# Kernel tuning notes

Hardware: AMD Instinct MI355X
Metric: run time of the kernel (lower is better)

The kernel has to match this reference:

```python
"""Hybrid bidirectional encoder trunk (parallel head groups, Hymba-style) applied to two request groups
with shared weights.

Inputs:
  x_prompt (BATCH, SEQ, D_MODEL), x_sample (DEC_BATCH, DEC_SEQ, D_MODEL)
  meta_tokens (N_META, D_MODEL) prepended to every sequence, dropped from outputs.
Each of DEPTH layers:
  h += 0.5 * SwiGLU1(RMSNorm(h))                                   (macaron half-step)
  u  = RMSNorm(h) @ w_in   -> [q | k | v | conv_B | conv_C | conv_h]
  attention head group: GQA, per-head RMS q/k norm, 2-D axial rotary, bidirectional, 128-query blocks
  conv head group: B * dwconv3_centred(C * h)
  h += concat(per-head RMSNorm(attn), per-group RMSNorm(conv)) @ w_out
  h += 0.5 * SwiGLU2(RMSNorm(h))                                   (macaron half-step)
Final RMSNorm. Outputs: y_prompt (BATCH, SEQ, D_MODEL), y_sample (DEC_BATCH, DEC_SEQ, D_MODEL).
"""
import jax, jax.numpy as jnp
from jax import lax

D_MODEL = 1024
BATCH = 4
SEQ = 4096
DEPTH = 4
DEC_BATCH = 8
DEC_SEQ = 8192

N_META = 16
GRID_W = 64
HEAD_DIM = 64
ATTN_WIDTH = 512
N_Q_HEADS = ATTN_WIDTH // HEAD_DIM
N_KV_HEADS = 2
KV_GROUP = N_Q_HEADS // N_KV_HEADS
KV_WIDTH = N_KV_HEADS * HEAD_DIM
CONV_WIDTH = D_MODEL - ATTN_WIDTH
CONV_GROUPS = CONV_WIDTH // HEAD_DIM
D_FF = 2816
Q_BLOCK = 128
ROPE_THETA = 10000.0
ROPE_PAIRS_AXIS = HEAD_DIM // 4
EPS = 1e-6
IN_WIDTH = ATTN_WIDTH + 2 * KV_WIDTH + 3 * CONV_WIDTH
SPLIT_POINTS = (ATTN_WIDTH,
                ATTN_WIDTH + KV_WIDTH,
                ATTN_WIDTH + 2 * KV_WIDTH,
                ATTN_WIDTH + 2 * KV_WIDTH + CONV_WIDTH,
                ATTN_WIDTH + 2 * KV_WIDTH + 2 * CONV_WIDTH)


def rms_norm(x, g):
    xf = x.astype(jnp.float32)
    y = xf * lax.rsqrt(jnp.mean(xf * xf, axis=-1, keepdims=True) + EPS)
    return (y * g.astype(jnp.float32)).astype(x.dtype)


def group_rms_norm(x, g, n_groups):
    b, l, w = x.shape
    xf = x.astype(jnp.float32).reshape(b, l, n_groups, w // n_groups)
    y = xf * lax.rsqrt(jnp.mean(xf * xf, axis=-1, keepdims=True) + EPS)
    return (y.reshape(b, l, w) * g.astype(jnp.float32)).astype(x.dtype)


def swiglu(x, w_gate, w_up, w_down):
    return (jax.nn.silu(x @ w_gate) * (x @ w_up)) @ w_down


def rope_tables(n_tokens):
    rows = n_tokens // GRID_W
    row = jnp.repeat(jnp.arange(rows, dtype=jnp.float32), GRID_W)
    col = jnp.tile(jnp.arange(GRID_W, dtype=jnp.float32), rows)
    row = jnp.concatenate([jnp.zeros((N_META,), jnp.float32), row])
    col = jnp.concatenate([jnp.zeros((N_META,), jnp.float32), col])
    freqs = ROPE_THETA ** (-jnp.arange(ROPE_PAIRS_AXIS, dtype=jnp.float32) / ROPE_PAIRS_AXIS)
    ang = jnp.concatenate([row[:, None] * freqs, col[:, None] * freqs], axis=-1)
    return jnp.cos(ang), jnp.sin(ang)


def apply_rope(x, cos, sin):
    b, l, h, d = x.shape
    xf = x.astype(jnp.float32).reshape(b, l, h, d // 2, 2)
    x0, x1 = xf[..., 0], xf[..., 1]
    c = cos[None, :, None, :]
    s = sin[None, :, None, :]
    out = jnp.stack([x0 * c - x1 * s, x0 * s + x1 * c], axis=-1)
    return out.reshape(b, l, h, d).astype(x.dtype)


def attend(qb, k, v):
    s = jnp.einsum("bqhgd,bkhd->bhgqk", qb, k, preferred_element_type=jnp.float32)
    p = jax.nn.softmax(s * (HEAD_DIM ** -0.5), axis=-1).astype(v.dtype)
    return jnp.einsum("bhgqk,bkhd->bqhgd", p, v)


def attention_group(a_q, a_k, a_v, q_gain, k_gain, cos, sin):
    b, l, _ = a_q.shape
    q = rms_norm(a_q.reshape(b, l, N_Q_HEADS, HEAD_DIM), q_gain)
    k = rms_norm(a_k.reshape(b, l, N_KV_HEADS, HEAD_DIM), k_gain)
    v = a_v.reshape(b, l, N_KV_HEADS, HEAD_DIM)
    q = apply_rope(q, cos, sin).reshape(b, l, N_KV_HEADS, KV_GROUP, HEAD_DIM)
    k = apply_rope(k, cos, sin)
    o_meta = attend(q[:, :N_META], k, v).reshape(b, N_META, ATTN_WIDTH)
    n = l - N_META
    n_blk = n // Q_BLOCK
    q_blocks = q[:, N_META:].reshape(b, n_blk, Q_BLOCK, N_KV_HEADS, KV_GROUP, HEAD_DIM)
    q_blocks = jnp.moveaxis(q_blocks, 1, 0)
    o = lax.map(lambda qb: attend(qb, k, v), q_blocks)
    o = jnp.moveaxis(o, 0, 1).reshape(b, n, ATTN_WIDTH)
    return jnp.concatenate([o_meta, o], axis=1)


def conv_group(c_b, c_c, c_h, w, bias):
    u = c_c * c_h
    up = jnp.pad(u, ((0, 0), (1, 1), (0, 0)))
    y = up[:, :-2] * w[0] + up[:, 1:-1] * w[1] + up[:, 2:] * w[2] + bias
    return c_b * y


def trunk(x, meta_tokens, ffn1_norm, ffn1_w_gate, ffn1_w_up, ffn1_w_down, mix_norm, w_in,
          q_norm, k_norm, conv_w, conv_b, attn_out_norm, conv_out_norm, w_out,
          ffn2_norm, ffn2_w_gate, ffn2_w_up, ffn2_w_down, final_norm):
    b, n, d = x.shape
    meta = jnp.broadcast_to(meta_tokens[None].astype(x.dtype), (b, N_META, d))
    h = jnp.concatenate([meta, x], axis=1)
    cos, sin = rope_tables(n)
    for l in range(DEPTH):
        h = h + 0.5 * swiglu(rms_norm(h, ffn1_norm[l]), ffn1_w_gate[l], ffn1_w_up[l], ffn1_w_down[l])
        u = rms_norm(h, mix_norm[l]) @ w_in[l]
        a_q, a_k, a_v, c_b, c_c, c_h = jnp.split(u, SPLIT_POINTS, axis=-1)
        y_att = attention_group(a_q, a_k, a_v, q_norm[l], k_norm[l], cos, sin)
        y_conv = conv_group(c_b, c_c, c_h, conv_w[l], conv_b[l])
        y_att = group_rms_norm(y_att, attn_out_norm[l], N_Q_HEADS)
        y_conv = group_rms_norm(y_conv, conv_out_norm[l], CONV_GROUPS)
        h = h + jnp.concatenate([y_att, y_conv], axis=-1) @ w_out[l]
        h = h + 0.5 * swiglu(rms_norm(h, ffn2_norm[l]), ffn2_w_gate[l], ffn2_w_up[l], ffn2_w_down[l])
    return rms_norm(h[:, N_META:], final_norm)


def setup_inputs(seed: int = 0) -> dict:
    key = jax.random.key(seed)
    ks = jax.random.split(key, 24)
    f32 = jnp.float32

    def nrm(k, shape, scale):
        return jax.random.normal(k, shape, f32) * scale

    def gain(k, shape):
        return 1.0 + 0.01 * jax.random.normal(k, shape, f32)

    return {
        "x_prompt": nrm(ks[0], (BATCH, SEQ, D_MODEL), 1.0),
        "x_sample": nrm(ks[1], (DEC_BATCH, DEC_SEQ, D_MODEL), 1.0),
        "meta_tokens": nrm(ks[2], (N_META, D_MODEL), 1.0),
        "ffn1_norm": gain(ks[3], (DEPTH, D_MODEL)),
        "ffn1_w_gate": nrm(ks[4], (DEPTH, D_MODEL, D_FF), D_MODEL ** -0.5),
        "ffn1_w_up": nrm(ks[5], (DEPTH, D_MODEL, D_FF), D_MODEL ** -0.5),
        "ffn1_w_down": nrm(ks[6], (DEPTH, D_FF, D_MODEL), D_FF ** -0.5),
        "mix_norm": gain(ks[7], (DEPTH, D_MODEL)),
        "w_in": nrm(ks[8], (DEPTH, D_MODEL, IN_WIDTH), D_MODEL ** -0.5),
        "q_norm": gain(ks[9], (DEPTH, HEAD_DIM)),
        "k_norm": gain(ks[10], (DEPTH, HEAD_DIM)),
        "conv_w": nrm(ks[11], (DEPTH, 3, CONV_WIDTH), 3 ** -0.5),
        "conv_b": nrm(ks[12], (DEPTH, CONV_WIDTH), 0.01),
        "attn_out_norm": gain(ks[13], (DEPTH, ATTN_WIDTH)),
        "conv_out_norm": gain(ks[14], (DEPTH, CONV_WIDTH)),
        "w_out": nrm(ks[15], (DEPTH, D_MODEL, D_MODEL), D_MODEL ** -0.5),
        "ffn2_norm": gain(ks[16], (DEPTH, D_MODEL)),
        "ffn2_w_gate": nrm(ks[17], (DEPTH, D_MODEL, D_FF), D_MODEL ** -0.5),
        "ffn2_w_up": nrm(ks[18], (DEPTH, D_MODEL, D_FF), D_MODEL ** -0.5),
        "ffn2_w_down": nrm(ks[19], (DEPTH, D_FF, D_MODEL), D_FF ** -0.5),
        "final_norm": gain(ks[20], (D_MODEL,)),
    }


def reference(x_prompt, x_sample, meta_tokens, ffn1_norm, ffn1_w_gate, ffn1_w_up, ffn1_w_down,
              mix_norm, w_in, q_norm, k_norm, conv_w, conv_b, attn_out_norm, conv_out_norm, w_out,
              ffn2_norm, ffn2_w_gate, ffn2_w_up, ffn2_w_down, final_norm):
    y_prompt = trunk(x_prompt, meta_tokens, ffn1_norm, ffn1_w_gate, ffn1_w_up, ffn1_w_down,
                     mix_norm, w_in, q_norm, k_norm, conv_w, conv_b, attn_out_norm, conv_out_norm,
                     w_out, ffn2_norm, ffn2_w_gate, ffn2_w_up, ffn2_w_down, final_norm)
    y_sample = trunk(x_sample, meta_tokens, ffn1_norm, ffn1_w_gate, ffn1_w_up, ffn1_w_down,
                     mix_norm, w_in, q_norm, k_norm, conv_w, conv_b, attn_out_norm, conv_out_norm,
                     w_out, ffn2_norm, ffn2_w_gate, ffn2_w_up, ffn2_w_down, final_norm)
    return (y_prompt, y_sample)
```

## Files before the change

### kernel.hip

```cpp
#include <hip/hip_runtime.h>
#include <hip/hip_cooperative_groups.h>
#include <hip/hip_bf16.h>
#include <cstdio>
#include <cstdint>
#include <cmath>
namespace cg = cooperative_groups;
namespace pg8 {
#define PG8_LAS __attribute__((address_space(3)))
typedef unsigned short bf16_t;
typedef short bf16x8 __attribute__((ext_vector_type(8)));
typedef float f32x4 __attribute__((ext_vector_type(4)));
typedef unsigned u32x4 __attribute__((ext_vector_type(4)));
constexpr int BM = 256, BK = 64, HALF = 128, HTB = HALF * BK * 2  , STAGE_BYTES = 8 * HTB, NXCD = 8, WGM = 8;

__host__ __device__ __forceinline__ int lds_byte(int r, int c) { const int st = (r >> 4) * 2 + (c >> 5), rr = r & 15, cc = c & 31, ob = rr * 64 + cc * 2; return st * 1024 + (ob ^ (((ob >> 9) & 1) << 5)); }
__host__ __device__ __forceinline__ void stage_rc(int b, int& R, int& C) { const int st = b / 1024, sb = b % 1024, swz = sb ^ (((sb >> 9) & 1) << 5); R = (st >> 1) * 16 + swz / 64; C = (st & 1) * 32 + (swz % 64) / 2; }
__host__ __device__ __forceinline__ int perm32(int rho) { const int n = rho >> 4, i = rho & 15; return 8 * (i >> 2) + 4 * n + (i & 3); }

struct Unit { int pm, pn; };
struct Gemm { const bf16_t* A; const bf16_t* Bt; int M, N, K; };

struct StaticOrder {
    int nM, nN, nwg, G, c;
    __host__ __device__ void init(int M, int N, int G_, int c_) { nM = M / BM; nN = N / BM; nwg = nM * nN; G = G_; c = c_; }
// ... 296 lines not shown
  kf[6]=*(const __attribute__((address_space(3))) bf16x8*)(kp+6144); kf[7]=*(const __attribute__((address_space(3))) bf16x8*)(kp+6656);
}
__device__ __forceinline__ void kload2(bf16x8*kf,lds_cptr kp,int j){ kf[2*j]=*(const __attribute__((address_space(3))) bf16x8*)(kp+j*2048); kf[2*j+1]=*(const __attribute__((address_space(3))) bf16x8*)(kp+j*2048+512); }
__device__ __forceinline__ s16x4 vtr(lds_cptr p){ return __builtin_bit_cast(s16x4,__builtin_amdgcn_ds_read_tr16_b64_v4i16((__attribute__((address_space(3))) v4i16_t*)p)); }
__device__ __forceinline__ float rowmax(const f32x16&p0,const f32x16&p1){
  float a=max3f(p0[0],p0[1],p1[0]),b=max3f(p0[2],p0[3],p1[1]);a=max3f(a,p1[2],p1[3]);
  #pragma unroll
  for(int r=4;r<16;r+=4){a=max3f(a,p0[r],p0[r+1]);b=max3f(b,p0[r+2],p0[r+3]);a=max3f(a,p1[r],p1[r+1]);b=max3f(b,p1[r+2],p1[r+3]);}
  const float m=max2f(a,b);
  auto rr=__builtin_amdgcn_permlane32_swap(__float_as_uint(m),__float_as_uint(m),false,false);
  return max2f(__uint_as_float(rr[0]),__uint_as_float(rr[1]));
}
__device__ __forceinline__ void pv(f32x16*o,int vb,bf16x8 pa0,bf16x8 pa1,bf16x8 pa2,bf16x8 pa3){
  #pragma unroll
  for(int d0=0;d0<2;++d0){s16x4 lo[4],hi[4];
    #pragma unroll
    for(int ks=0;ks<4;++ks){
      asm volatile("ds_read_b64_tr_b16 %0,%1 offset:%c2":"=&v"(lo[ks]):"v"(vb),"i"(d0*4096+ks*1024):"memory");
      asm volatile("ds_read_b64_tr_b16 %0,%1 offset:%c2":"=&v"(hi[ks]):"v"(vb),"i"(d0*4096+ks*1024+512):"memory");}
    asm volatile("s_waitcnt lgkmcnt(0)":::"memory");SBAR();
    #define PK(k) (bf16x8){lo[k][0],lo[k][1],lo[k][2],lo[k][3],hi[k][0],hi[k][1],hi[k][2],hi[k][3]}
    o[d0]=__builtin_amdgcn_mfma_f32_32x32x16_bf16(pa0,PK(0),o[d0],0,0,0);
    o[d0]=__builtin_amdgcn_mfma_f32_32x32x16_bf16(pa1,PK(1),o[d0],0,0,0);
    o[d0]=__builtin_amdgcn_mfma_f32_32x32x16_bf16(pa2,PK(2),o[d0],0,0,0);
    o[d0]=__builtin_amdgcn_mfma_f32_32x32x16_bf16(pa3,PK(3),o[d0],0,0,0);
    #undef PK
  }
}

template<int THRL> __device__ __forceinline__ void attn_unit(long qrow0,int is_meta,long kvbase,int NR,long metarow,int h,const bf16*Q,const bf16*__restrict__ K,const bf16*__restrict__ V,bf16*O,char*shm){
  int tid_=threadIdx.x; asm volatile("":"+v"(tid_)); const int tid=tid_,lane=tid&63,r32=lane&31,hi=lane>>5; const int wid=__builtin_amdgcn_readfirstlane(tid>>6);
  const long qrow_l=is_meta?(metarow+(long)(r32&15)):(qrow0+wid*QBLK+r32);
  const int h_l=is_meta?(h+2*(wid&1)+(r32>>4)):h;
  const bf16*Qw=Q+qrow_l*QP+h_l*D;
  const bf16*Kh=K+(h>>2)*D,*Vh=V+(h>>2)*D;
  const unsigned lds0=(unsigned)(uintptr_t)shm;
  float*wsf=(float*)(shm+LDS_WS)+wid*64;
  const bf16*ksrc=Kh+(long)lane*KP+wid*8;
  const bf16*vsrc=Vh+(long)(16*(wid&3)+(lane>>2))*KP+(wid>>2)*32+(lane&3)*8;
  #define TROW(t) (kvbase+(long)(t)*KVBLK)
  const unsigned kdst=lds0+LDS_K+wid*1024, vdst=lds0+LDS_V+wid*1024;
  #define DMA_K(t,slot) glds16(ksrc+TROW(t)*KP,(unsigned)__builtin_amdgcn_readfirstlane(kdst+(slot)))
  #define DMA_V(t,slot) glds16(vsrc+TROW(t)*KP,(unsigned)__builtin_amdgcn_readfirstlane(vdst+(slot)))
  const int vb0=(int)(lds0+LDS_V)+((lane>>4)&1)*32+(lane&3)*8+(4*hi+((lane&15)>>2))*64;
  const char*Kbase=shm+LDS_K; bf16x8 kf[8];
  const lds_cptr shm3=(lds_cptr)shm; const lds_cptr kp0=shm3+LDS_K+hi*1024+r32*16; const lds_cptr vp0=shm3+LDS_V+((lane>>4)&1)*32+(lane&3)*8+(4*hi+((lane&15)>>2))*64;
  const int NT=NR+2;
  DMA_K(0,0);DMA_V(0,0);DMA_K(1,SLOTB);
  bf16x8 qr[4];
  #pragma unroll
  for(int d0=0;d0<4;++d0)qr[d0]=*reinterpret_cast<const bf16x8*>(&Qw[d0*16+hi*8]);
  float mhat=0.f,l_reg=0.f;f32x16 o[2];o[0]=f32x16{};o[1]=f32x16{};f32x16 negm=f32x16{};asm volatile("":"+v"(negm));
  #define CMASK(P0,P1,t) do{ mmask(P0,P1,(t)>=NT-2,(t)==NT-1); }while(0)
  bool resc=false;
  #define START(P0,P1) do{ const float rm=rowmax(P0,P1); resc=false; \
    { const float dl=rm; mhat=fadd_s(mhat,dl); \
      _Pragma("unroll") for(int r=0;r<16;++r){P0[r]=fsub_s(P0[r],dl);P1[r]=fsub_s(P1[r],dl);} \
      _Pragma("unroll") for(int r=0;r<16;++r)negm[r]=-mhat; asm volatile("":"+v"(negm)); } \
    _Pragma("unroll") for(int r=0;r<16;++r)P0[r]=__builtin_amdgcn_exp2f(P0[r]); }while(0)
  #define RESC() do{ if(resc){ asm volatile("s_waitcnt lgkmcnt(0)":::"memory"); \
      _Pragma("unroll") for(int d_=0;d_<2;++d_) _Pragma("unroll") for(int r=0;r<16;++r)o[d_][r]*=wsf[crow(r,hi)]; } }while(0)
  f32x16 pA0,pA1,pB0,pB1;
  int sl_prev=0,sl_cur=0,sl_next=SLOTB;
  #define ROT() do{sl_prev=sl_cur;sl_cur=sl_next;sl_next=(sl_next==(NSLOT-1)*SLOTB)?0:sl_next+SLOTB;}while(0)
  DMA_K(2,2*SLOTB);
  WAIT_BAR(3);
  qkt(pA0,pA1,Kbase,qr,negm,r32,hi);asm volatile("s_nop 15\n\ts_nop 7":"+v"(pA0),"+v"(pA1));
  START(pA0,pA1);
  _Pragma("unroll") for(int r=0;r<16;++r)pA1[r]=__builtin_amdgcn_exp2f(pA1[r]);
  WAIT_BAR(0);
  DMA_K(3,0);DMA_V(1,SLOTB);
  ROT();
  kload8(kf,kp0+sl_cur);
  WAIT_BAR(2);
  s16x4 vlo[8],vhi[8]; u32x4 pw0,pw1,pw2,pw3;
  #define PKW(P,B) cvtpk_s(P[B],P[B+1])
  #define PAF(k) __builtin_bit_cast(bf16x8,pw##k)
  #define VFR(i) (bf16x8){vlo[i][0],vlo[i][1],vlo[i][2],vlo[i][3],vhi[i][0],vhi[i][1],vhi[i][2],vhi[i][3]}
  #define PIN(x) asm volatile("":"+v"(x))
  #define MX3(a,b,c) __builtin_fmaxf(__builtin_fmaxf((a),(b)),(c))
  #define GAPA(MF,A0,A1,A2,A3,W0,W1,PW) do{ MF; sacc+=A0; sacc+=A1; sacc+=A2; sacc+=A3; PIN(sacc); W0; W1; PIN(PW); SBAR(); }while(0)
  #define EX(v) __builtin_amdgcn_exp2f(v)
  #define GAPB(MF,X,B) do{ MF; X[B]=EX(X[B]); X[B+1]=EX(X[B+1]); X[B+2]=EX(X[B+2]); X[B+3]=EX(X[B+3]); PIN(X); SBAR(); }while(0)
  #define VRD(i) do{ vlo[i]=vtr(vp_+(((i)>>2)*4096+((i)&3)*1024)); vhi[i]=vtr(vp_+(((i)>>2)*4096+((i)&3)*1024+512)); }while(0)
  #define KRD(G,j) do{ if(G){ kload2(kf,kp0+sl_next,j); SBAR(); } }while(0)
  #define STEP(C0,C1,P0,P1,t,GK,GV,GL) do{ SBAR(); \
    const lds_cptr vp_=vp0+sl_prev; \
    VRD(0); SBAR(); float sacc=(P0[0]+P0[1]); \
    GAPA(C0=__builtin_amdgcn_mfma_f32_32x32x16_bf16(kf[0],qr[0],negm,0,0,0), P0[2],P0[3],P0[4],P0[5],     pw0[0]=PKW(P0,0), pw0[1]=PKW(P0,2), pw0); \
    VRD(4); SBAR(); GAPA(C1=__builtin_amdgcn_mfma_f32_32x32x16_bf16(kf[1],qr[0],negm,0,0,0), P0[6],P0[7],P0[8],P0[9],     pw0[2]=PKW(P0,4), pw0[3]=PKW(P0,6), pw0); \
    VRD(1); SBAR(); GAPA(C0=__builtin_amdgcn_mfma_f32_32x32x16_bf16(kf[2],qr[1],C0,0,0,0),   P0[10],P0[11],P0[12],P0[13], pw1[0]=PKW(P0,8), pw1[1]=PKW(P0,10), pw1); \
    VRD(5); SBAR(); GAPA(C1=__builtin_amdgcn_mfma_f32_32x32x16_bf16(kf[3],qr[1],C1,0,0,0),   P0[14],P0[15],P1[0],P1[1],   pw1[2]=PKW(P0,12),pw1[3]=PKW(P0,14), pw1); \
    VRD(2); SBAR(); GAPA(C0=__builtin_amdgcn_mfma_f32_32x32x16_bf16(kf[4],qr[2],C0,0,0,0),   P1[2],P1[3],P1[4],P1[5],     pw2[0]=PKW(P1,0), pw2[1]=PKW(P1,2), pw2); \
    VRD(6); SBAR(); GAPA(C1=__builtin_amdgcn_mfma_f32_32x32x16_bf16(kf[5],qr[2],C1,0,0,0),   P1[6],P1[7],P1[8],P1[9],     pw2[2]=PKW(P1,4), pw2[3]=PKW(P1,6), pw2); \
    VRD(3); SBAR(); GAPA(C0=__builtin_amdgcn_mfma_f32_32x32x16_bf16(kf[6],qr[3],C0,0,0,0),   P1[10],P1[11],P1[12],P1[13], pw3[0]=PKW(P1,8), pw3[1]=PKW(P1,10), pw3); \
    VRD(7); SBAR(); GAPA(C1=__builtin_amdgcn_mfma_f32_32x32x16_bf16(kf[7],qr[3],C1,0,0,0),   P1[14],P1[15],0.f,0.f,       pw3[2]=PKW(P1,12),pw3[3]=PKW(P1,14), pw3); \
    l_reg+=sacc; \
    if(GK){DMA_K((t)+3,sl_cur);} if(GV){DMA_V((t)+1,sl_next);} \
    CMASK(C0,C1,t); \
    { float a=MX3(C0[0],C0[1],C1[0]),b=MX3(C0[2],C0[3],C1[1]); a=MX3(a,C1[2],C1[3]); \
      _Pragma("unroll") for(int r=4;r<16;r+=4){a=MX3(a,C0[r],C0[r+1]);b=MX3(b,C0[r+2],C0[r+3]);a=MX3(a,C1[r],C1[r+1]);b=MX3(b,C1[r+2],C1[r+3]);} \
      float rm=__builtin_fmaxf(a,b); { auto rr=__builtin_amdgcn_permlane32_swap(__float_as_uint(rm),__float_as_uint(rm),false,false); rm=__builtin_fmaxf(__uint_as_float(rr[0]),__uint_as_float(rr[1])); } \
      resc=false; \
      if(__builtin_expect(__any(rm>(float)THRL),0)){ const float dl=__builtin_fmaxf(rm,0.f); mhat+=dl; \
        _Pragma("unroll") for(int r=0;r<16;++r){C0[r]-=dl;C1[r]-=dl;} \
        _Pragma("unroll") for(int r=0;r<16;++r)negm[r]=-mhat; asm volatile("":"+v"(negm)); \
        const float f=__builtin_amdgcn_exp2f(-dl); l_reg*=f; if(hi==0)wsf[r32]=f; resc=true; } } \
    SBAR(); \
    GAPB(o[0]=__builtin_amdgcn_mfma_f32_32x32x16_bf16(PAF(0),VFR(0),o[0],0,0,0), C0,0); \
    GAPB(o[1]=__builtin_amdgcn_mfma_f32_32x32x16_bf16(PAF(0),VFR(4),o[1],0,0,0), C0,4); \
    KRD(GL,0); GAPB(o[0]=__builtin_amdgcn_mfma_f32_32x32x16_bf16(PAF(1),VFR(1),o[0],0,0,0), C0,8); \
    KRD(GL,1); GAPB(o[1]=__builtin_amdgcn_mfma_f32_32x32x16_bf16(PAF(1),VFR(5),o[1],0,0,0), C0,12); \
    KRD(GL,2); GAPB(o[0]=__builtin_amdgcn_mfma_f32_32x32x16_bf16(PAF(2),VFR(2),o[0],0,0,0), C1,0); \
    KRD(GL,3); GAPB(o[1]=__builtin_amdgcn_mfma_f32_32x32x16_bf16(PAF(2),VFR(6),o[1],0,0,0), C1,4); \
    GAPB(o[0]=__builtin_amdgcn_mfma_f32_32x32x16_bf16(PAF(3),VFR(3),o[0],0,0,0), C1,8); \
    GAPB(o[1]=__builtin_amdgcn_mfma_f32_32x32x16_bf16(PAF(3),VFR(7),o[1],0,0,0), C1,12); \
    }while(0)
  int t=1;
  #undef CMASK
  #define CMASK(P0,P1,t) do{}while(0)
  for(;t+5<NT;t+=2){
    STEP(pB0,pB1,pA0,pA1,t,true,true,true);     WAIT_BAR(2); RESC(); ROT();
    STEP(pA0,pA1,pB0,pB1,t+1,true,true,true);   WAIT_BAR(2); RESC(); ROT();
  }
  #undef CMASK
  #define CMASK(P0,P1,t) do{ mmask(P0,P1,(t)>=NT-2,(t)==NT-1); }while(0)
  #define ENDW(tt) do{ if((tt)+3<NT){WAIT_BAR(2);} else if((tt)+2<NT){WAIT_BAR(1);} else {WAIT_BAR(0);} }while(0)
  for(;t+1<NT;t+=2){
    STEP(pB0,pB1,pA0,pA1,t,(t+3<NT),(t+1<NT),(t+1<NT));       ENDW(t);   RESC(); ROT();
    STEP(pA0,pA1,pB0,pB1,t+1,(t+4<NT),(t+2<NT),(t+2<NT));     ENDW(t+1); RESC(); ROT();
  }
  STEP(pB0,pB1,pA0,pA1,NT-1,false,false,false); RESC();
  { float sacc=pB0[0]+pB0[1]; _Pragma("unroll") for(int r=2;r<16;++r)sacc+=pB0[r]; _Pragma("unroll") for(int r=0;r<16;++r)sacc+=pB1[r]; l_reg+=sacc;
    pw0=(u32x4){PKW(pB0,0),PKW(pB0,2),PKW(pB0,4),PKW(pB0,6)};pw1=(u32x4){PKW(pB0,8),PKW(pB0,10),PKW(pB0,12),PKW(pB0,14)};pw2=(u32x4){PKW(pB1,0),PKW(pB1,2),PKW(pB1,4),PKW(pB1,6)};pw3=(u32x4){PKW(pB1,8),PKW(pB1,10),PKW(pB1,12),PKW(pB1,14)};
    SBAR(); pv(o,vb0+sl_cur,PAF(0),PAF(1),PAF(2),PAF(3)); }
  #undef PKW
  #undef PAF
  #undef VFR
  #undef PIN
  #undef MX3
  #undef GAPA
  #undef GAPB
  #undef EX
  #undef VRD
  #undef KRD
  #undef STEP
  #undef ENDW
  {auto rr=__builtin_amdgcn_permlane32_swap(__float_as_uint(l_reg),__float_as_uint(l_reg),false,false);l_reg=__uint_as_float(rr[0])+__uint_as_float(rr[1]);}
  if(hi==0)wsf[32+r32]=l_reg;asm volatile("s_waitcnt lgkmcnt(0)":::"memory");
  float rli[16];
  #pragma unroll
  for(int r=0;r<16;++r)rli[r]=__builtin_amdgcn_rcpf(wsf[32+crow(r,hi)]);
  { bf16*stg=(bf16*)(shm+LDS_OST)+wid*2048;
    #pragma unroll
    for(int r=0;r<16;++r){const int orow=crow(r,hi);
      #pragma unroll
      for(int d0=0;d0<2;++d0)stg[orow*64+d0*32+r32]=__float2bfloat16(o[d0][r]*rli[r]);}
    asm volatile("s_waitcnt lgkmcnt(0)":::"memory");
    #pragma unroll
    for(int i=0;i<4;++i){const int row=i*8+(lane>>3),ch=lane&7; const u32x4 w=*(const u32x4*)(stg+row*64+ch*8);
      float x[8];
      #pragma unroll
      for(int e=0;e<4;++e){x[2*e]=__uint_as_float(w[e]<<16); x[2*e+1]=__uint_as_float(w[e]&0xffff0000u);}
      float ss=((x[0]*x[0]+x[1]*x[1])+(x[2]*x[2]+x[3]*x[3]))+((x[4]*x[4]+x[5]*x[5])+(x[6]*x[6]+x[7]*x[7]));
      ss+=__shfl_xor(ss,1); ss+=__shfl_xor(ss,2); ss+=__shfl_xor(ss,4);
      const float rn=rsqrtf(ss*(1.0f/64.0f)+1e-6f);
      u32x4 v; v.x=cvtpk_s(x[0]*rn,x[1]*rn); v.y=cvtpk_s(x[2]*rn,x[3]*rn); v.z=cvtpk_s(x[4]*rn,x[5]*rn); v.w=cvtpk_s(x[6]*rn,x[7]*rn);
      const long orow_g=is_meta?(metarow+(row&15)):(qrow0+wid*QBLK+row);
      const int h_o=is_meta?(h+2*wid+(row>>4)):h;
      const bool ok=(!is_meta)||(wid<2);
      if(ok) ATTN_STORE16(O+orow_g*OP+h_o*D+ch*8,v);} }
  asm volatile("s_waitcnt lgkmcnt(0)\n\ts_barrier":::"memory");
  #undef DMA_K
  #undef TROW
  #undef DMA_V
  #undef CMASK
  #undef START
  #undef RESC
  #undef ROT
}
constexpr int ATTN_LDS_BYTES=LDS_BYTES;
#undef SBAR
#undef WAIT_BAR
}

constexpr int NWAVES = 8;
constexpr int DM = 1024, DFF = 2816, NIN = 2304, DEPTH = 4;
constexpr int NREAL = 81920, MB = 81920, MP = 82688;
constexpr int NSEQ = 12;
constexpr size_t MiB = 1u << 20;
constexpr size_t WS_CTL = 0, WS_ROPE = 65536, WS_STATS = 131072, WS_W = 6 * MiB, WS_H = 165 * MiB, WS_BIG = 327 * MiB;
constexpr size_t WS_END = WS_BIG + (size_t)MP * 2816 * 2;
constexpr size_t W_GU = (size_t)2 * DFF * DM, W_D = (size_t)DM * DFF, W_IN = (size_t)NIN * DM, W_OUT = (size_t)DM * DM;
constexpr size_t WL_1GU = 0, WL_1D = WL_1GU + W_GU, WL_IN = WL_1D + W_D, WL_OUT = WL_IN + W_IN, WL_2GU = WL_OUT + W_OUT, WL_2D = WL_2GU + W_GU, WL_SZ = WL_2D + W_D;
static_assert(WS_STATS + (size_t)MP * 16 * 4 <= WS_W && WS_W + WL_SZ * 2 * DEPTH <= WS_H && WS_H + (size_t)MP * DM * 2 <= WS_BIG, "ws map");
constexpr int CTL_WORDS = 16384, CW_BAR = 4096;
constexpr int RING_BYTES = 131072, LDS_BYTES = 147456;
static_assert(attn_body::ATTN_LDS_BYTES <= RING_BYTES, "attention LDS");

#define LAS __attribute__((address_space(3)))
typedef unsigned short bf16;
typedef unsigned v4u __attribute__((ext_vector_type(4)));
typedef float f32x4 __attribute__((ext_vector_type(4)));
__device__ __forceinline__ unsigned f2bf(float f) { unsigned u = __builtin_bit_cast(unsigned, f); return (u + 0x7fffu + ((u >> 16) & 1u)) >> 16; }
__device__ __forceinline__ unsigned pk2(float lo, float hi) { return f2bf(lo) | (f2bf(hi) << 16); }
__device__ __forceinline__ float bflo(unsigned w) { return __builtin_bit_cast(float, w << 16); }
__device__ __forceinline__ float bfhi(unsigned w) { return __builtin_bit_cast(float, w & 0xffff0000u); }
__device__ __forceinline__ float wave_sum(float v) {
#pragma unroll
    for (int o = 1; o < 64; o <<= 1) v += __shfl_xor(v, o);
    return v;
}
__device__ __forceinline__ void tr_item(const float* W, int K, int N, const float* gain, bf16* WT, int drow0, LAS float* scr, int k0, int n0, int lane) {
#pragma unroll 16
    for (int i = 0; i < 32; ++i) { const int kk = 2 * i + (lane >> 5); const float g = gain ? gain[k0 + kk] : 1.0f; scr[kk * 33 + (lane & 31)] = g * W[(size_t)(k0 + kk) * N + n0 + (lane & 31)]; }
    asm volatile("s_waitcnt lgkmcnt(0)" ::: "memory");
    const int c = lane & 7;
#pragma unroll
    for (int j = 0; j < 4; ++j) { const int n = (lane >> 3) + 8 * j; const LAS float* s = scr + (8 * c) * 33 + n;
        v4u o; o.x = pk2(s[0 * 33], s[1 * 33]); o.y = pk2(s[2 * 33], s[3 * 33]); o.z = pk2(s[4 * 33], s[5 * 33]); o.w = pk2(s[6 * 33], s[7 * 33]);
        *(v4u*)(WT + (size_t)(drow0 + n) * K + k0 + 8 * c) = o; }
    asm volatile("s_waitcnt lgkmcnt(0)" ::: "memory");
}
__device__ __forceinline__ int win_drow(int n0) {
    if (n0 < 1280) { const int hd = n0 >> 6, bj = (n0 >> 5) & 1; return 256 * (hd >> 2) + 128 * bj + 32 * (hd & 3); }
    if (n0 < 1792) { const int t = (n0 - 1280) >> 7, w = (n0 - 1280) & 127; return 1280 + 256 * t + w; }
    { const int t = (n0 - 1792) >> 7, w = (n0 - 1792) & 127; return 1280 + 256 * t + 128 + w; }
}
__device__ __forceinline__ long seq_base(int q) { return q < 4 ? 4096L * q : 16384L + 8192L * (q - 4); }

#define GAS __attribute__((address_space(1)))
#define XB_TMO      128
#define XB_XCNT(j)  (256  + 64 * (j))
#define XB_XSUB(j)  (1280 + 64 * (j))
#define XB_XGEN(j)  (2304 + 64 * (j))
#define XB_TOP      3328
#define XB_TOPGEN   3392
#define XCD_BAR_WORDS 3456
#define XB_SPIN_CAP (1u << 18)

__device__ __forceinline__ unsigned xb_ld(unsigned* p)              { return __hip_atomic_load(p, __ATOMIC_RELAXED, __HIP_MEMORY_SCOPE_AGENT); }
__device__ __forceinline__ unsigned xb_add(unsigned* p, unsigned v) { return __hip_atomic_fetch_add(p, v, __ATOMIC_RELAXED, __HIP_MEMORY_SCOPE_AGENT); }
__device__ __forceinline__ unsigned xb_xcc_id() { return (unsigned)__builtin_amdgcn_s_getreg((3 << 11) | 20) & 0xFu; }
#define XB_SPIN(cond, bar) do { unsigned _sp = 0; while (cond) { __builtin_amdgcn_s_sleep(1); \
    if ((++_sp & 255u) == 0u) { if (xb_ld(&(bar)[XB_TMO])) break; if (_sp > XB_SPIN_CAP) { atomicAdd(&(bar)[XB_TMO], 1u); break; } } } } while (0)

struct XcdBarrier {
    unsigned* bar; unsigned x;
    volatile LAS unsigned* st;
};

__device__ __forceinline__ XcdBarrier xcd_barrier_post(unsigned* bar, volatile LAS unsigned* st) {
    XcdBarrier b; b.bar = bar; b.x = xb_xcc_id(); b.st = st;
    if (threadIdx.x == 0) (void)xb_add(&bar[XB_XCNT(b.x)], 1u);
    return b;
}
__device__ __forceinline__ void xcd_barrier_complete(unsigned* bar, unsigned x, unsigned& nloc, unsigned& nx) {
    const unsigned G = gridDim.x * gridDim.y * gridDim.z;
    unsigned sum, cnt, mine, sp = 0u;
    for (;;) {
        sum = 0u; cnt = 0u; mine = 0u;
#pragma unroll
        for (unsigned j = 0; j < 16; ++j) { const unsigned c = xb_ld(&bar[XB_XCNT(j)]); sum += c; cnt += (c > 0u) ? 1u : 0u; mine = (j == x) ? c : mine; }
        if (sum == G) break;
        __builtin_amdgcn_s_sleep(1);
        if ((++sp & 255u) == 0u) { if (xb_ld(&bar[XB_TMO])) break; if (sp > XB_SPIN_CAP) { atomicAdd(&bar[XB_TMO], 1u); break; } }
    }
    nloc = mine > 0u ? mine : 1u; nx = cnt > 0u ? cnt : 1u;
}

__device__ __forceinline__ void xcd_barrier(const XcdBarrier& b) {
    asm volatile("s_waitcnt vmcnt(0)" ::: "memory");
    __syncthreads();
    if (threadIdx.x == 0) {
        unsigned* bar = b.bar;
        __builtin_amdgcn_s_waitcnt(0);
        unsigned nloc = b.st[0], nx = b.st[1];
        if (nloc == 0u) { xcd_barrier_complete(bar, b.x, nloc, nx); b.st[0] = nloc; b.st[1] = nx; }
        const unsigned old = xb_add(&bar[XB_XSUB(b.x)], 1u);
        const unsigned gen = old / nloc;
        if (old + 1u == (gen + 1u) * nloc) {
            __builtin_amdgcn_fence(__ATOMIC_RELEASE, "agent");
            asm volatile("s_waitcnt vmcnt(0)" ::: "memory");
            const unsigned og = xb_add(&bar[XB_TOP], 1u);
            const unsigned tg = og / nx;
            if (og + 1u == (tg + 1u) * nx) xb_add(&bar[XB_TOPGEN], 1u);
            else XB_SPIN(xb_ld(&bar[XB_TOPGEN]) == tg, bar);
            __builtin_amdgcn_fence(__ATOMIC_ACQUIRE, "agent");
            xb_add(&bar[XB_XGEN(b.x)], 1u);
            asm volatile("s_waitcnt vmcnt(0)" ::: "memory");
        } else {
            XB_SPIN(xb_ld(&bar[XB_XGEN(b.x)]) == gen, bar);
            __builtin_amdgcn_fence(__ATOMIC_ACQUIRE, "agent");
            asm volatile("s_waitcnt vmcnt(0)" ::: "memory");
        }
    }
    __syncthreads();
}

static_assert(CW_BAR + XCD_BAR_WORDS <= CTL_WORDS && CTL_WORDS * 4 <= (int)WS_ROPE, "ctl map");

struct Args { const float* in[21]; float* out; unsigned char* ws; };

__global__ void __launch_bounds__(NWAVES * 64, 2) hymba_fwd(Args args) {
    extern __shared__ __attribute__((aligned(16))) unsigned char lds[];
    cg::grid_group grid = cg::this_grid();
    const int tid = threadIdx.x, lane0 = tid & 63, wave = __builtin_amdgcn_readfirstlane(tid >> 6);
    const int G = gridDim.x, bx = blockIdx.x;
    const int gw = bx * NWAVES + wave, NGW = G * NWAVES;
    unsigned char* ws = args.ws;
    unsigned* ctl = (unsigned*)(ws + WS_CTL);
    float* rope = (float*)(ws + WS_ROPE);
    float* stats = (float*)(ws + WS_STATS);
    bf16* Wb = (bf16*)(ws + WS_W);
    bf16* HB = (bf16*)(ws + WS_H);
    bf16* BIG = (bf16*)(ws + WS_BIG);
    bf16* ACT = BIG;
    bf16* Qb = BIG; bf16* Kb = BIG + (size_t)MP * 512; bf16* Vb = BIG + (size_t)MP * 640; bf16* CBb = BIG + (size_t)MP * 768; bf16* Ub = BIG + (size_t)MP * 1280; bf16* Yb = BIG + (size_t)MP * 1792;
    LAS unsigned char* ldsp = (LAS unsigned char*)lds;
    const float* x_prompt = args.in[0]; const float* x_sample = args.in[1]; const float* meta = args.in[2];

    {
        const int lane = lane0;
        for (int i = bx * (NWAVES * 64) + tid; i < CTL_WORDS; i += G * NWAVES * 64) ctl[i] = 0u;
        if (tid < 2) ((LAS unsigned*)(ldsp + RING_BYTES + 128))[tid] = 0u;
        { const int gt = bx * (NWAVES * 64) + tid;
          if (gt < 2048) { const int pos = gt >> 4, i = gt & 15; const double fr = exp2(-(double)i * (13.287712379549449 / 16.0)); double s, c; sincos((double)pos * fr, &s, &c); rope[2 * gt] = (float)c; rope[2 * gt + 1] = (float)s; } }
        LAS float* scr = (LAS float*)(ldsp + wave * 16384);
        constexpr int I_GU = 16 * 88, I_D = 44 * 32, I_IN = 16 * 72, I_OUT = 16 * 32, I_L = 4 * I_GU + 2 * I_D + I_IN + I_OUT;
        for (int it = gw; it < DEPTH * I_L; it += NGW) {
            const int l = it / I_L; int r = it % I_L; bf16* WL = Wb + (size_t)l * WL_SZ;
            if (r < 4 * I_GU) { const int which = r / I_GU; r %= I_GU; const int kb = r / 88, nb = r % 88, n0 = 32 * nb;
                const float* W = args.in[(which < 2 ? 4 : 17) + (which & 1)] + (size_t)l * DM * DFF; const float* gn = args.in[which < 2 ? 3 : 16] + l * DM;
                tr_item(W, DM, DFF, gn, WL + (which < 2 ? WL_1GU : WL_2GU), 256 * (n0 >> 7) + (n0 & 127) + ((which & 1) ? 128 : 0), scr, 64 * kb, n0, lane); continue; }
            r -= 4 * I_GU;
            if (r < 2 * I_D) { const int which = r / I_D; r %= I_D; const int kb = r / 32, nb = r % 32;
                tr_item(args.in[which ? 19 : 6] + (size_t)l * DFF * DM, DFF, DM, nullptr, WL + (which ? WL_2D : WL_1D), 32 * nb, scr, 64 * kb, 32 * nb, lane); continue; }
            r -= 2 * I_D;
            if (r < I_IN) { const int kb = r / 72, nb = r % 72;
                tr_item(args.in[8] + (size_t)l * DM * NIN, DM, NIN, args.in[7] + l * DM, WL + WL_IN, win_drow(32 * nb), scr, 64 * kb, 32 * nb, lane); continue; }
            r -= I_IN;
            { const int kb = r / 32, nb = r % 32; const int k0 = 64 * kb;
              const float* gn = (k0 < 512) ? (args.in[13] + l * 512 + 0) : (args.in[14] + l * 512 - 512);
              tr_item(args.in[15] + (size_t)l * DM * DM, DM, DM, gn, WL + WL_OUT, 32 * nb, scr, k0, 32 * nb, lane); }
        }
        for (int row0 = gw; row0 < MP; row0 += 2 * NGW) {
            f32x4 v[2][4]; float ss[2]; const int rows[2] = {row0, row0 + NGW};
#pragma unroll
            for (int r = 0; r < 2; ++r) { const int row = rows[r]; const float* src = nullptr;
                if (row < 16384) src = x_prompt + (size_t)row * DM; else if (row < NREAL) src = x_sample + (size_t)(row - 16384) * DM;
                else if (row < MP) { const int i = (row - MB) & 63; if (i < 16) src = meta + (size_t)i * DM; }
#pragma unroll
                for (int j = 0; j < 4; ++j) v[r][j] = src ? ((const f32x4*)src)[lane + 64 * j] : (f32x4){0.f, 0.f, 0.f, 0.f}; }
#pragma unroll
            for (int r = 0; r < 2; ++r) { float s = 0.f;
#pragma unroll
                for (int j = 0; j < 4; ++j) s += (v[r][j][0] * v[r][j][0] + v[r][j][1] * v[r][j][1]) + (v[r][j][2] * v[r][j][2] + v[r][j][3] * v[r][j][3]);
                ss[r] = wave_sum(s); }
#pragma unroll
            for (int r = 0; r < 2; ++r) { const int row = rows[r]; if (row < MP) {
#pragma unroll
                for (int j = 0; j < 4; ++j)
                    ((unsigned long long*)(HB + (size_t)row * DM))[lane + 64 * j] = (unsigned long long)pk2(v[r][j][0], v[r][j][1]) | ((unsigned long long)pk2(v[r][j][2], v[r][j][3]) << 32);
                if (lane < 16) stats[(size_t)row * 16 + lane] = (lane == 0) ? ss[r] : 0.f; } }
        }
    }
    grid.sync();
    const XcdBarrier xbar = xcd_barrier_post(ctl + CW_BAR, (volatile LAS unsigned*)(ldsp + RING_BYTES + 128));

    for (int l = 0; l < DEPTH; ++l) {
        const bf16* WL = Wb + (size_t)l * WL_SZ;
        for (int s = 0; s < 2; ++s) {
            if (s == 1) {
#ifndef NO_WIN
                { pg8::Gemm g{HB, WL + WL_IN, MP, NIN, DM}; pg8::StaticOrder S; S.init(MP, NIN, G, bx);
                  pg8::EpiWin E{Qb, Kb, Vb, CBb, Ub, stats, args.in[9] + l * 64, args.in[10] + l * 64, rope};
                  pg8::gemm_phase<pg8::EpiWin, pg8::StaticOrder, true, true>(ldsp, g, S, E); }
#endif

                xcd_barrier(xbar);
                {
                    int lane = lane0; asm volatile("" : "+v"(lane));
                    const float* cw = args.in[11] + (size_t)l * 3 * 512; const float* cbias = args.in[12] + (size_t)l * 512;
                    LAS volatile unsigned* qslot = (LAS volatile unsigned*)(ldsp + RING_BYTES);
                    constexpr int UPG_S = 4 * 32 + 1, UPG_P = 4 * 16 + 1, NU_S = 8 * 2 * UPG_S, NU_P = 4 * 2 * UPG_P, NU = NU_S + NU_P, NCH = MP / 64;
                    for (;;) {
                        if (tid == 0) qslot[0] = atomicAdd(ctl + l, 1u);
                        __syncthreads();
                        const int idx = __builtin_amdgcn_readfirstlane((int)qslot[0]);
                        if (idx >= NU + NCH) break;
                        if (idx < NU) {
                            int q, rem, nqb;
                            if (idx < NU_S) { q = 4 + idx / (2 * UPG_S); rem = idx % (2 * UPG_S); nqb = 32; } else { const int i2 = idx - NU_S; q = i2 / (2 * UPG_P); rem = i2 % (2 * UPG_P); nqb = 16; }
                            const int upg = 4 * nqb + 1, kvg = rem / upg, r2 = rem % upg;
                            const int is_meta = (r2 == 4 * nqb) ? 1 : 0, h = is_meta ? 4 * kvg : 4 * kvg + r2 / nqb, b = is_meta ? 0 : r2 % nqb;
                            const long sb = seq_base(q);
#ifndef NO_ATT
                            attn_body::attn_unit<8>(sb + 256L * b, is_meta, sb + 64L * q, nqb * 4, (long)(MB + 64 * q), h,
                                (const attn_body::bf16*)Qb, (const attn_body::bf16*)Kb, (const attn_body::bf16*)Vb, (attn_body::bf16*)Yb, (char*)lds);
#endif
                        } else {
                            f32x4 w0[2], w1[2], w2[2], bb[2];
#pragma unroll
                            for (int j = 0; j < 2; ++j) { w0[j] = *(const f32x4*)(cw + 8 * lane + 4 * j); w1[j] = *(const f32x4*)(cw + 512 + 8 * lane + 4 * j); w2[j] = *(const f32x4*)(cw + 1024 + 8 * lane + 4 * j); bb[j] = *(const f32x4*)(cbias + 8 * lane + 4 * j); }
                            const int rbase = (idx - NU) * 64 + wave * 8;
                            for (int rr = 0; rr < 8; ++rr) {
                                const int row = rbase + rr;
                                long prev = -1, next = -1; bool valid = true;
                                if (row < NREAL) { const int q = row < 16384 ? (row >> 12) : 4 + ((row - 16384) >> 13); const int nlen = row < 16384 ? 4096 : 8192; const int n = row & (nlen - 1);
                                    prev = (n == 0) ? (long)(MB + 64 * q + 15) : (long)row - 1; next = (n == nlen - 1) ? -1L : (long)row + 1; }
                                else { const int q = (row - MB) >> 6, i = (row - MB) & 63; valid = i < 16; prev = (i == 0) ? -1L : (long)row - 1; next = (i == 15) ? seq_base(q) : (long)row + 1; }
                                v4u* yo = (v4u*)(Yb + (size_t)row * 1024 + 512) + lane;
                                if (!valid) { *yo = (v4u){0u, 0u, 0u, 0u}; *((v4u*)(Yb + (size_t)row * 1024) + lane) = (v4u){0u, 0u, 0u, 0u}; continue; }
                                const v4u uc = *((const v4u*)(Ub + (size_t)row * 512) + lane);
                                const v4u up = prev >= 0 ? *((const v4u*)(Ub + (size_t)prev * 512) + lane) : (v4u){0u, 0u, 0u, 0u};
                                const v4u un = next >= 0 ? *((const v4u*)(Ub + (size_t)next * 512) + lane) : (v4u){0u, 0u, 0u, 0u};
                                const v4u cbv = *((const v4u*)(CBb + (size_t)row * 512) + lane);
                                float y[8]; float ss = 0.f;
#pragma unroll
                                for (int e = 0; e < 8; ++e) { const int wi = e >> 1; const bool hi_ = e & 1;
                                    const float a = hi_ ? bfhi(up[wi]) : bflo(up[wi]), b = hi_ ? bfhi(uc[wi]) : bflo(uc[wi]), c = hi_ ? bfhi(un[wi]) : bflo(un[wi]), d = hi_ ? bfhi(cbv[wi]) : bflo(cbv[wi]);
                                    const float t = a * w0[e >> 2][e & 3] + b * w1[e >> 2][e & 3] + c * w2[e >> 2][e & 3] + bb[e >> 2][e & 3];
                                    y[e] = d * t; ss += y[e] * y[e]; }
                                ss += __shfl_xor(ss, 1); ss += __shfl_xor(ss, 2); ss += __shfl_xor(ss, 4);
                                const float rn = rsqrtf(ss * (1.0f / 64.0f) + 1e-6f);
                                v4u o; o.x = pk2(y[0] * rn, y[1] * rn); o.y = pk2(y[2] * rn, y[3] * rn); o.z = pk2(y[4] * rn, y[5] * rn); o.w = pk2(y[6] * rn, y[7] * rn);
                                *yo = o;
                            }
                            __syncthreads();
                        }
                    }
                }
                xcd_barrier(xbar);
#ifndef NO_WOUT
                { const int Mr = (l == DEPTH - 1) ? NREAL : MP; pg8::Gemm g{Yb, WL + WL_OUT, Mr, DM, DM}; pg8::StaticOrder S; S.init(Mr, DM, G, bx);
                  pg8::EpiResid E{HB, stats, 1.0f};
                  pg8::gemm_phase<pg8::EpiResid, pg8::StaticOrder, true, true>(ldsp, g, S, E); }
#endif

                xcd_barrier(xbar);
            }
#ifndef NO_GU
            { const int Mr = (l == DEPTH - 1 && s == 1) ? NREAL : MP; pg8::Gemm g{HB, WL + (s ? WL_2GU : WL_1GU), Mr, 2 * DFF, DM}; pg8::StaticOrder S; S.init(Mr, 2 * DFF, G, bx);
              pg8::EpiGateUp E{ACT, stats, DFF};
              pg8::gemm_phase<pg8::EpiGateUp, pg8::StaticOrder, true, true>(ldsp, g, S, E); }
#endif

            xcd_barrier(xbar);
#ifndef NO_DOWN
            { const int Mr = (l == DEPTH - 1 && s == 1) ? NREAL : MP; pg8::Gemm g{ACT, WL + (s ? WL_2D : WL_1D), Mr, DM, DFF}; pg8::StaticOrder S; S.init(Mr, DM, G, bx);
              pg8::EpiResid E{HB, stats, 0.5f};
              pg8::gemm_phase<pg8::EpiResid, pg8::StaticOrder, true, true>(ldsp, g, S, E); }
#endif

            xcd_barrier(xbar);
        }
    }
    {
        int lane = lane0; asm volatile("" : "+v"(lane));
        const float* fn = args.in[20]; f32x4 gnv[4];
#pragma unroll
        for (int j = 0; j < 4; ++j) gnv[j] = ((const f32x4*)fn)[lane + 64 * j];
        for (int row0 = gw; row0 < NREAL; row0 += 2 * NGW) {
            unsigned long long w[2][4];
#pragma unroll
            for (int r = 0; r < 2; ++r) { const int row = row0 + r * NGW < NREAL ? row0 + r * NGW : row0;
#pragma unroll
                for (int j = 0; j < 4; ++j) w[r][j] = ((const unsigned long long*)(HB + (size_t)row * DM))[lane + 64 * j]; }
#pragma unroll
            for (int r = 0; r < 2; ++r) { const int row = row0 + r * NGW; f32x4 v[4]; float ss = 0.f;
#pragma unroll
                for (int j = 0; j < 4; ++j) { const unsigned lo = (unsigned)w[r][j], hi = (unsigned)(w[r][j] >> 32);
                    v[j][0] = bflo(lo); v[j][1] = bfhi(lo); v[j][2] = bflo(hi); v[j][3] = bfhi(hi); ss += (v[j][0] * v[j][0] + v[j][1] * v[j][1]) + (v[j][2] * v[j][2] + v[j][3] * v[j][3]); }
                const float rs = rsqrtf(wave_sum(ss) * (1.0f / 1024.0f) + 1e-6f);
                if (row < NREAL) {
#pragma unroll
                    for (int j = 0; j < 4; ++j) ((f32x4*)(args.out + (size_t)row * DM))[lane + 64 * j] = v[j] * rs * gnv[j]; } }
        }
    }
}

extern "C" void kernel_launch(void* const* d_in, const int* in_sizes, int n_in, void* d_out, int out_size, void* d_ws, size_t ws_size, hipStream_t stream) {
    static int grid = 0;
    if (grid == 0) {
        if (n_in != 21 || out_size != NREAL * DM || ws_size < WS_END || in_sizes[8] != DEPTH * DM * NIN) {
            fprintf(stderr, "kernel_launch: unexpected shapes: n_in %d out %d ws %zu (need %zu) w_in %d\n", n_in, out_size, ws_size, (size_t)WS_END, n_in > 8 ? in_sizes[8] : -1); grid = -1; return; }
        int dev = 0, cus = 0, per_cu = 0;
        (void)hipGetDevice(&dev); (void)hipDeviceGetAttribute(&cus, hipDeviceAttributeMultiprocessorCount, dev);
        if (hipFuncSetAttribute((const void*)hymba_fwd, hipFuncAttributeMaxDynamicSharedMemorySize, LDS_BYTES) != hipSuccess) { fprintf(stderr, "kernel_launch: hipFuncSetAttribute failed\n"); grid = -1; return; }
        (void)hipOccupancyMaxActiveBlocksPerMultiprocessor(&per_cu, (const void*)hymba_fwd, NWAVES * 64, LDS_BYTES);
        if (per_cu < 1) { fprintf(stderr, "kernel_launch: occupancy query says %d blocks per CU\n", per_cu); per_cu = 1; }
        (void)hipGetLastError();
        grid = cus;
    }
    if (grid < 0) return;
    Args a{};
    for (int i = 0; i < 21; ++i) a.in[i] = (const float*)d_in[i];
    a.out = (float*)d_out; a.ws = (unsigned char*)d_ws;
    void* kargs[] = {&a};
    hipError_t e = hipLaunchCooperativeKernel((const void*)hymba_fwd, dim3(grid), dim3(NWAVES * 64), kargs, LDS_BYTES, stream);
    if (e != hipSuccess) fprintf(stderr, "cooperative launch failed: %s (grid %d)\n", hipGetErrorString(e), grid);
}
```

Before: 18.95 ms.

## Defer per-layer weight conversion to idle blocks after the FFN1 down GEMM

Up front, only layer 0's weights are now converted from fp32 to bf16 with their norm gains folded in. Each later layer's conversion runs after the first macaron down-projection of the previous layer, on blocks that had no leftover GEMM tile in that phase. This shortens the serial prologue and uses tail-imbalance idle time to hide weight preparation. The risk is that blocks which did get the extra tiles wait at the barrier while others convert, which could lengthen that phase, and LDS scratch reuse must not collide with the GEMM.

```diff
diff --git a/kernel.hip b/kernel.hip
--- a/kernel.hip
+++ b/kernel.hip
@@ -622,6 +622,24 @@
 
 struct Args { const float* in[21]; float* out; unsigned char* ws; };
 
+#define CONVERT_LAYER(LC, W0, NW) do { const int lc__ = (LC), w0__ = (W0), nw__ = (NW); { const int l = lc__; LAS float* scr = (LAS float*)(ldsp + wave * 16384); \
+        constexpr int I_GU = 16 * 88, I_D = 44 * 32, I_IN = 16 * 72, I_OUT = 16 * 32, I_L = 4 * I_GU + 2 * I_D + I_IN + I_OUT; \
+        for (int it = w0__; it < I_L; it += nw__) { \
+            int r = it; bf16* WL = Wb + (size_t)l * WL_SZ; \
+            if (r < 4 * I_GU) { const int which = r / I_GU; r %= I_GU; const int kb = r / 88, nb = r % 88, n0 = 32 * nb; \
+                const float* W = args.in[(which < 2 ? 4 : 17) + (which & 1)] + (size_t)l * DM * DFF; const float* gn = args.in[which < 2 ? 3 : 16] + l * DM; \
+                tr_item(W, DM, DFF, gn, WL + (which < 2 ? WL_1GU : WL_2GU), 256 * (n0 >> 7) + (n0 & 127) + ((which & 1) ? 128 : 0), scr, 64 * kb, n0, lane); continue; } \
+            r -= 4 * I_GU; \
+            if (r < 2 * I_D) { const int which = r / I_D; r %= I_D; const int kb = r / 32, nb = r % 32; \
+                tr_item(args.in[which ? 19 : 6] + (size_t)l * DFF * DM, DFF, DM, nullptr, WL + (which ? WL_2D : WL_1D), 32 * nb, scr, 64 * kb, 32 * nb, lane); continue; } \
+            r -= 2 * I_D; \
+            if (r < I_IN) { const int kb = r / 72, nb = r % 72; \
+                tr_item(args.in[8] + (size_t)l * DM * NIN, DM, NIN, args.in[7] + l * DM, WL + WL_IN, win_drow(32 * nb), scr, 64 * kb, 32 * nb, lane); continue; } \
+            r -= I_IN; \
+            { const int kb = r / 32, nb = r % 32; const int k0 = 64 * kb; \
+              const float* gn = (k0 < 512) ? (args.in[13] + l * 512 + 0) : (args.in[14] + l * 512 - 512); \
+              tr_item(args.in[15] + (size_t)l * DM * DM, DM, DM, gn, WL + WL_OUT, 32 * nb, scr, k0, 32 * nb, lane); } \
+        } } } while (0)
 __global__ void __launch_bounds__(NWAVES * 64, 2) hymba_fwd(Args args) {
     extern __shared__ __attribute__((aligned(16))) unsigned char lds[];
     cg::grid_group grid = cg::this_grid();
@@ -646,24 +664,7 @@
         if (tid < 2) ((LAS unsigned*)(ldsp + RING_BYTES + 128))[tid] = 0u;
         { const int gt = bx * (NWAVES * 64) + tid;
           if (gt < 2048) { const int pos = gt >> 4, i = gt & 15; const double fr = exp2(-(double)i * (13.287712379549449 / 16.0)); double s, c; sincos((double)pos * fr, &s, &c); rope[2 * gt] = (float)c; rope[2 * gt + 1] = (float)s; } }
-        LAS float* scr = (LAS float*)(ldsp + wave * 16384);
-        constexpr int I_GU = 16 * 88, I_D = 44 * 32, I_IN = 16 * 72, I_OUT = 16 * 32, I_L = 4 * I_GU + 2 * I_D + I_IN + I_OUT;
-        for (int it = gw; it < DEPTH * I_L; it += NGW) {
-            const int l = it / I_L; int r = it % I_L; bf16* WL = Wb + (size_t)l * WL_SZ;
-            if (r < 4 * I_GU) { const int which = r / I_GU; r %= I_GU; const int kb = r / 88, nb = r % 88, n0 = 32 * nb;
-                const float* W = args.in[(which < 2 ? 4 : 17) + (which & 1)] + (size_t)l * DM * DFF; const float* gn = args.in[which < 2 ? 3 : 16] + l * DM;
-                tr_item(W, DM, DFF, gn, WL + (which < 2 ? WL_1GU : WL_2GU), 256 * (n0 >> 7) + (n0 & 127) + ((which & 1) ? 128 : 0), scr, 64 * kb, n0, lane); continue; }
-            r -= 4 * I_GU;
-            if (r < 2 * I_D) { const int which = r / I_D; r %= I_D; const int kb = r / 32, nb = r % 32;
-                tr_item(args.in[which ? 19 : 6] + (size_t)l * DFF * DM, DFF, DM, nullptr, WL + (which ? WL_2D : WL_1D), 32 * nb, scr, 64 * kb, 32 * nb, lane); continue; }
-            r -= 2 * I_D;
-            if (r < I_IN) { const int kb = r / 72, nb = r % 72;
-                tr_item(args.in[8] + (size_t)l * DM * NIN, DM, NIN, args.in[7] + l * DM, WL + WL_IN, win_drow(32 * nb), scr, 64 * kb, 32 * nb, lane); continue; }
-            r -= I_IN;
-            { const int kb = r / 32, nb = r % 32; const int k0 = 64 * kb;
-              const float* gn = (k0 < 512) ? (args.in[13] + l * 512 + 0) : (args.in[14] + l * 512 - 512);
-              tr_item(args.in[15] + (size_t)l * DM * DM, DM, DM, gn, WL + WL_OUT, 32 * nb, scr, k0, 32 * nb, lane); }
-        }
+        CONVERT_LAYER(0, gw, NGW);
         for (int row0 = gw; row0 < MP; row0 += 2 * NGW) {
             f32x4 v[2][4]; float ss[2]; const int rows[2] = {row0, row0 + NGW};
 #pragma unroll
@@ -770,7 +771,10 @@
 #ifndef NO_DOWN
             { const int Mr = (l == DEPTH - 1 && s == 1) ? NREAL : MP; pg8::Gemm g{ACT, WL + (s ? WL_2D : WL_1D), Mr, DM, DFF}; pg8::StaticOrder S; S.init(Mr, DM, G, bx);
               pg8::EpiResid E{HB, stats, 0.5f};
-              pg8::gemm_phase<pg8::EpiResid, pg8::StaticOrder, true, true>(ldsp, g, S, E); }
+              pg8::gemm_phase<pg8::EpiResid, pg8::StaticOrder, true, true>(ldsp, g, S, E);
+              if (s == 0 && l + 1 < DEPTH) {
+                  const int extra = S.nwg % G, first = extra ? extra : 0;
+                  if (bx >= first) { int lane = lane0; asm volatile("" : "+v"(lane)); CONVERT_LAYER(l + 1, (bx - first) * NWAVES + wave, (G - first) * NWAVES); } } }
 #endif
 
             xcd_barrier(xbar);
```

Result: no change. 18.81 ms (-0.7%).
